# Kernel tuning notes

Hardware: AMD Instinct MI355X
Metric: run time of the kernel (lower is better)

Reference implementation:

```python
"""One inference step (two layers) of a hybrid streaming encoder trunk.

Each layer: RMSNorm -> ONE combined input projection whose columns are split into
  [pooling channels (4 groups x 128) | short-conv B, C, v (3 x 512) | branch gates (2 x D)]
  branch A: multi-scale causal pooling mixer (trailing means over 2/4/8/16 positions minus
            the token, per-group linear map to D/4 each -> D wide, per-channel scale)
  branch B: short gated convolution y_b = W_b(B * dwconv3_causal(C * v)) -> D wide
  merge:    sigmoid(gate_a) * y_a + sigmoid(gate_b) * y_b, then ONE output projection, residual add
  then RMSNorm -> gated ConvFFN: up-projection (2F), causal depthwise width-3 conv,
            silu(gate) * value, down-projection, residual add.
One final RMSNorm.

Inputs:
  x_prompt  (BATCH, SEQ, D_MODEL)          first SEQ frames of new streams (positions 0..SEQ-1)
  x_sample  (DEC_BATCH, DEC_SEQ, D_MODEL)  next frames of running streams (positions PAST_LEN..)
  state_pool (DEPTH, DEC_BATCH, POOL_HIST, POOL_WIDTH)  last 15 pooling-input rows
  state_conv (DEPTH, DEC_BATCH, CONV_K-1, CONV_WIDTH)   last 2 rows of C*v (short-conv input)
  state_ffn  (DEPTH, DEC_BATCH, CONV_K-1, 2*D_FF)       last 2 up-projected FFN rows
  followed by the weights (leading DEPTH axis per layer).

Output tuple:
  (y_prompt   (BATCH, SEQ, D_MODEL),
   y_sample   (DEC_BATCH, DEC_SEQ, D_MODEL),
   pool_prompt (DEPTH, BATCH, POOL_HIST, POOL_WIDTH),
   conv_prompt (DEPTH, BATCH, CONV_K-1, CONV_WIDTH),
   ffn_prompt  (DEPTH, BATCH, CONV_K-1, 2*D_FF),
   pool_sample (DEPTH, DEC_BATCH, POOL_HIST, POOL_WIDTH),
   conv_sample (DEPTH, DEC_BATCH, CONV_K-1, CONV_WIDTH),
   ffn_sample  (DEPTH, DEC_BATCH, CONV_K-1, 2*D_FF))
"""
import jax, jax.numpy as jnp
from jax import lax

D_MODEL = 1024
BATCH = 8
SEQ = 4096
DEPTH = 2
DEC_BATCH = 16
DEC_SEQ = 64
PAST_LEN = 1024

POOL_WINDOWS = (2, 4, 8, 16)
POOL_GROUPS = 4
POOL_GROUP_DIM = 128
POOL_WIDTH = POOL_GROUPS * POOL_GROUP_DIM
POOL_OUT_GROUP = D_MODEL // POOL_GROUPS
POOL_HIST = max(POOL_WINDOWS) - 1
CONV_WIDTH = D_MODEL // 2
CONV_K = 3
N_BRANCH = 2
IN_WIDTH = POOL_WIDTH + 3 * CONV_WIDTH + N_BRANCH * D_MODEL
D_FF = 2816
EPS = 1e-6


def rmsnorm(x, g):
    xf = x.astype(jnp.float32)
    y = xf * lax.rsqrt(jnp.mean(xf * xf, axis=-1, keepdims=True) + EPS)
    return (y * g.astype(jnp.float32)).astype(x.dtype)


def causal_dwconv(u, buf, w):
    """u (B,S,C), buf (B,K-1,C) previous rows, w (K,C). Returns y (B,S,C), new buf."""
    S = u.shape[1]
    ext = jnp.concatenate([buf.astype(u.dtype), u], axis=1)
    y = sum(ext[:, k:k + S] * w[k] for k in range(CONV_K))
    return y, ext[:, -(CONV_K - 1):]


def pool_mixer(u, buf, pos, w_map, scale):
    """Multi-scale trailing-mean pooling minus identity.
    u (B,S,POOL_WIDTH), buf (B,POOL_HIST,POOL_WIDTH), pos (S,) absolute positions."""
    B, S, _ = u.shape
    ext = jnp.concatenate([buf.astype(u.dtype), u], axis=1)
    cs = jnp.cumsum(ext.astype(jnp.float32), axis=1)
    cs = jnp.pad(cs, ((0, 0), (1, 0), (0, 0)))
    outs = []
    for gi, win in enumerate(POOL_WINDOWS):
        sl = slice(gi * POOL_GROUP_DIM, (gi + 1) * POOL_GROUP_DIM)
        hi = cs[:, POOL_HIST + 1:POOL_HIST + 1 + S, sl]
        lo = cs[:, POOL_HIST + 1 - win:POOL_HIST + 1 - win + S, sl]
        cnt = jnp.minimum(win, pos + 1).astype(jnp.float32)[None, :, None]
        outs.append((hi - lo) / cnt)
    pooled = jnp.stack(outs, axis=2)
    mixed = (pooled - u.reshape(B, S, POOL_GROUPS, POOL_GROUP_DIM).astype(jnp.float32)).astype(u.dtype)
    y = jnp.einsum('bsgc,gcd->bsgd', mixed, w_map).reshape(B, S, D_MODEL)
    return y * scale, ext[:, -POOL_HIST:]


def layer(x, pool_buf, conv_buf, ffn_buf, pos, norm_mix_g, w_in, b_gate, w_pool_map,
          pool_scale, conv_w, w_conv_out, w_o, norm_ffn_g, w_up, ffn_conv_w, ffn_conv_b, w_down):
    h = rmsnorm(x, norm_mix_g)
    proj = jnp.einsum('bsd,de->bse', h, w_in)
    o = 0
    u_pool = proj[..., o:o + POOL_WIDTH]; o += POOL_WIDTH
    gb = proj[..., o:o + CONV_WIDTH]; o += CONV_WIDTH
    gc = proj[..., o:o + CONV_WIDTH]; o += CONV_WIDTH
    v = proj[..., o:o + CONV_WIDTH]; o += CONV_WIDTH
    gate_logits = proj[..., o:o + N_BRANCH * D_MODEL] + b_gate
    y_a, new_pool = pool_mixer(u_pool, pool_buf, pos, w_pool_map, pool_scale)
    cv, new_conv = causal_dwconv(gc * v, conv_buf, conv_w)
    y_b = jnp.einsum('bsc,cd->bsd', gb * cv, w_conv_out)
    gates = jax.nn.sigmoid(gate_logits.astype(jnp.float32)).astype(x.dtype)
    merged = gates[..., :D_MODEL] * y_a + gates[..., D_MODEL:] * y_b
    x = x + jnp.einsum('bsd,de->bse', merged, w_o)
    h = rmsnorm(x, norm_ffn_g)
    up = jnp.einsum('bsd,df->bsf', h, w_up)
    upc, new_ffn = causal_dwconv(up, ffn_buf, ffn_conv_w)
    upc = upc + ffn_conv_b
    act = jax.nn.silu(upc[..., D_FF:]) * upc[..., :D_FF]
    x = x + jnp.einsum('bsf,fd->bsd', act, w_down)
    return x, new_pool, new_conv, new_ffn


def setup_inputs(seed: int = 0) -> dict:
    key = jax.random.key(seed)
    ks = jax.random.split(key, 24)
    f32 = jnp.float32
    nrm = lambda k, shape, s: (jax.random.normal(k, shape, f32) * s)
    return {
        "x_prompt": nrm(ks[0], (BATCH, SEQ, D_MODEL), 1.0),
        "x_sample": nrm(ks[1], (DEC_BATCH, DEC_SEQ, D_MODEL), 1.0),
        "state_pool": nrm(ks[2], (DEPTH, DEC_BATCH, POOL_HIST, POOL_WIDTH), 1.0),
        "state_conv": nrm(ks[3], (DEPTH, DEC_BATCH, CONV_K - 1, CONV_WIDTH), 1.0),
        "state_ffn": nrm(ks[4], (DEPTH, DEC_BATCH, CONV_K - 1, 2 * D_FF), 1.0),
        "norm_mix_g": 1.0 + nrm(ks[5], (DEPTH, D_MODEL), 0.05),
        "w_in": nrm(ks[6], (DEPTH, D_MODEL, IN_WIDTH), D_MODEL ** -0.5),
        "b_gate": nrm(ks[7], (DEPTH, N_BRANCH * D_MODEL), 0.05),
        "w_pool_map": nrm(ks[8], (DEPTH, POOL_GROUPS, POOL_GROUP_DIM, POOL_OUT_GROUP), POOL_GROUP_DIM ** -0.5),
        "pool_scale": 1.0 + nrm(ks[9], (DEPTH, D_MODEL), 0.05),
        "conv_w": nrm(ks[10], (DEPTH, CONV_K, CONV_WIDTH), CONV_K ** -0.5),
        "w_conv_out": nrm(ks[11], (DEPTH, CONV_WIDTH, D_MODEL), CONV_WIDTH ** -0.5),
        "w_o": nrm(ks[12], (DEPTH, D_MODEL, D_MODEL), D_MODEL ** -0.5),
        "norm_ffn_g": 1.0 + nrm(ks[13], (DEPTH, D_MODEL), 0.05),
        "w_up": nrm(ks[14], (DEPTH, D_MODEL, 2 * D_FF), D_MODEL ** -0.5),
        "ffn_conv_w": nrm(ks[15], (DEPTH, CONV_K, 2 * D_FF), CONV_K ** -0.5),
        "ffn_conv_b": nrm(ks[16], (DEPTH, 2 * D_FF), 0.02),
        "w_down": nrm(ks[17], (DEPTH, D_FF, D_MODEL), D_FF ** -0.5),
        "final_norm_g": 1.0 + nrm(ks[18], (D_MODEL,), 0.05),
    }


def reference(x_prompt, x_sample, state_pool, state_conv, state_ffn, norm_mix_g, w_in, b_gate,
              w_pool_map, pool_scale, conv_w, w_conv_out, w_o, norm_ffn_g, w_up, ffn_conv_w,
              ffn_conv_b, w_down, final_norm_g):
    S_p = x_prompt.shape[1]
    S_s = x_sample.shape[1]
    pos_p = jnp.arange(S_p, dtype=jnp.int32)
    pos_s = PAST_LEN + jnp.arange(S_s, dtype=jnp.int32)
    zp_pool = jnp.zeros((x_prompt.shape[0], POOL_HIST, POOL_WIDTH), x_prompt.dtype)
    zp_conv = jnp.zeros((x_prompt.shape[0], CONV_K - 1, CONV_WIDTH), x_prompt.dtype)
    zp_ffn = jnp.zeros((x_prompt.shape[0], CONV_K - 1, 2 * D_FF), x_prompt.dtype)

    xp, xs = x_prompt, x_sample
    pp, cp, fp, ps, cs_, fs = [], [], [], [], [], []
    for l in range(DEPTH):
        params = (norm_mix_g[l], w_in[l], b_gate[l], w_pool_map[l], pool_scale[l], conv_w[l],
                  w_conv_out[l], w_o[l], norm_ffn_g[l], w_up[l], ffn_conv_w[l], ffn_conv_b[l], w_down[l])
        xp, a, b, c = layer(xp, zp_pool, zp_conv, zp_ffn, pos_p, *params)
        pp.append(a); cp.append(b); fp.append(c)
        xs, a, b, c = layer(xs, state_pool[l], state_conv[l], state_ffn[l], pos_s, *params)
        ps.append(a); cs_.append(b); fs.append(c)

    y_prompt = rmsnorm(xp, final_norm_g)
    y_sample = rmsnorm(xs, final_norm_g)
    return (y_prompt, y_sample, jnp.stack(pp), jnp.stack(cp), jnp.stack(fp),
            jnp.stack(ps), jnp.stack(cs_), jnp.stack(fs))
```

## Files before the change

kernel.hip:

```cpp
#include <hip/hip_runtime.h>
#include <hip/hip_cooperative_groups.h>
#include <cstdio>
#include <cstdint>
namespace cg = cooperative_groups;

namespace pg8 {
#define PG8_LAS __attribute__((address_space(3)))
typedef unsigned short bf16_t;
typedef short bf16x8 __attribute__((ext_vector_type(8)));
typedef float f32x4 __attribute__((ext_vector_type(4)));
typedef unsigned u32x4 __attribute__((ext_vector_type(4)));
constexpr int BM = 256, BK = 64, HALF = 128, HTB = HALF * BK * 2, STAGE_BYTES = 8 * HTB, NXCD = 8, WGM = 8;

__host__ __device__ __forceinline__ int lds_byte(int r, int c) { const int st = (r >> 4) * 2 + (c >> 5), rr = r & 15, cc = c & 31, ob = rr * 64 + cc * 2; return st * 1024 + (ob ^ (((ob >> 9) & 1) << 5)); }
__host__ __device__ __forceinline__ void stage_rc(int b, int& R, int& C) { const int st = b / 1024, sb = b % 1024, swz = sb ^ (((sb >> 9) & 1) << 5); R = (st >> 1) * 16 + swz / 64; C = (st & 1) * 32 + (swz % 64) / 2; }
__host__ __device__ __forceinline__ int perm32(int rho) { const int n = rho >> 4, i = rho & 15; return 8 * (i >> 2) + 4 * n + (i & 3); }

struct Unit { int pm, pn; };
struct Gemm { const bf16_t* A; const bf16_t* Bt; int M, N, K, lda, apn_shift, apn_bytes; };

struct StaticOrder {
    int nM, nN, nwg, G, c;
    __host__ __device__ void init(int M, int N, int G_, int c_) { nM = M / BM; nN = N / BM; nwg = nM * nN; G = G_; c = c_; }
    __host__ __device__ bool next(int i, Unit& u) const {
// ... 422 lines not shown
                        float yv = bv[e] + wv2[e] * xv, yg = bg[e] + wg2[e] * xg;
                        if (m > 0) {
                            const float pv = x[ai][0][m > 0 ? m - 1 : 0][n][e], pg = x[ai][1][m > 0 ? m - 1 : 0][n][e];
                            asm volatile("s_nop 4\n\t"
                                "v_fmac_f32_dpp %0, %2, %4 row_shr:1 row_mask:0xf bank_mask:0xf bound_ctrl:1\n\t"
                                "v_fmac_f32_dpp %1, %3, %6 row_shr:1 row_mask:0xf bank_mask:0xf bound_ctrl:1\n\t"
                                "v_fmac_f32_dpp %0, %2, %5 row_shr:2 row_mask:0xf bank_mask:0xf bound_ctrl:1\n\t"
                                "v_fmac_f32_dpp %1, %3, %7 row_shr:2 row_mask:0xf bank_mask:0xf bound_ctrl:1\n\t"
                                "v_fmac_f32_dpp %0, %8, %4 row_shl:15 row_mask:0xf bank_mask:0xf bound_ctrl:1\n\t"
                                "v_fmac_f32_dpp %1, %9, %6 row_shl:15 row_mask:0xf bank_mask:0xf bound_ctrl:1\n\t"
                                "v_fmac_f32_dpp %0, %8, %5 row_shl:14 row_mask:0xf bank_mask:0xf bound_ctrl:1\n\t"
                                "v_fmac_f32_dpp %1, %9, %7 row_shl:14 row_mask:0xf bank_mask:0xf bound_ctrl:1"
                                : "+v"(yv), "+v"(yg) : "v"(xv), "v"(xg), "v"(wv1[e]), "v"(wv0[e]), "v"(wg1[e]), "v"(wg0[e]), "v"(pv), "v"(pg));
                        } else {
                            yv += wv1[e] * e1v[e] + wv0[e] * e2v[e]; yg += wg1[e] * e1g[e] + wg0[e] * e2g[e];
                            asm volatile("s_nop 4\n\t"
                                "v_fmac_f32_dpp %0, %2, %4 row_shr:1 row_mask:0xf bank_mask:0xf bound_ctrl:1\n\t"
                                "v_fmac_f32_dpp %1, %3, %6 row_shr:1 row_mask:0xf bank_mask:0xf bound_ctrl:1\n\t"
                                "v_fmac_f32_dpp %0, %2, %5 row_shr:2 row_mask:0xf bank_mask:0xf bound_ctrl:1\n\t"
                                "v_fmac_f32_dpp %1, %3, %7 row_shr:2 row_mask:0xf bank_mask:0xf bound_ctrl:1"
                                : "+v"(yv), "+v"(yg) : "v"(xv), "v"(xg), "v"(wv1[e]), "v"(wv0[e]), "v"(wg1[e]), "v"(wg0[e]));
                        }
                        av[e] = yg * sigmoidf_(yg) * yv;
                    }
                    const unsigned lo = pk2(av[0], av[1]), hi = pk2(av[2], av[3]);
                    if (n == 0) { pk[ai][m][0] = lo; pk[ai][m][1] = hi; }
                    else { u32x4 w; w.x = pk[ai][m][0]; w.y = pk[ai][m][1]; w.z = lo; w.w = hi;
                        *(u32x4*)(ACT + ((size_t)pm * 256 + ai * 128 + wr * 64 + m * 16 + fr) * FF + pn * 128 + lc0) = w; }
                }
            }
        }
    }
};

#define XB_TMO      128
#define XB_XCNT(j)  (256  + 64 * (j))
#define XB_XSUB(j)  (1280 + 64 * (j))
#define XB_XGEN(j)  (2304 + 64 * (j))
#define XB_TOP      3328
#define XB_TOPGEN   3392
#define XCD_BAR_WORDS 3456
#define XB_SPIN_CAP (1u << 18)
__device__ __forceinline__ unsigned xb_ld(unsigned* p)              { return __hip_atomic_load(p, __ATOMIC_RELAXED, __HIP_MEMORY_SCOPE_AGENT); }
__device__ __forceinline__ unsigned xb_add(unsigned* p, unsigned v) { return __hip_atomic_fetch_add(p, v, __ATOMIC_RELAXED, __HIP_MEMORY_SCOPE_AGENT); }
__device__ __forceinline__ unsigned xb_xcc_id() { return (unsigned)__builtin_amdgcn_s_getreg((3 << 11) | 20) & 0xFu; }
#define XB_SPIN(cond, bar) do { unsigned _sp = 0; while (cond) { __builtin_amdgcn_s_sleep(1); \
    if ((++_sp & 255u) == 0u) { if (xb_ld(&(bar)[XB_TMO])) break; if (_sp > XB_SPIN_CAP) { atomicAdd(&(bar)[XB_TMO], 1u); break; } } } } while (0)
struct XcdBarrier { unsigned* bar; unsigned x; volatile LAS unsigned* st; };
__device__ __forceinline__ XcdBarrier xcd_barrier_post(unsigned* bar, volatile LAS unsigned* st) {
    XcdBarrier b; b.bar = bar; b.x = xb_xcc_id(); b.st = st;
    if (threadIdx.x == 0) (void)xb_add(&bar[XB_XCNT(b.x)], 1u);
    return b;
}
__device__ __forceinline__ void xcd_barrier_complete(unsigned* bar, unsigned x, unsigned& nloc, unsigned& nx) {
    const unsigned G = gridDim.x * gridDim.y * gridDim.z;
    unsigned sum, cnt, mine, sp = 0u;
    for (;;) {
        sum = 0u; cnt = 0u; mine = 0u;
#pragma unroll
        for (unsigned j = 0; j < 16; ++j) { const unsigned c = xb_ld(&bar[XB_XCNT(j)]); sum += c; cnt += (c > 0u) ? 1u : 0u; mine = (j == x) ? c : mine; }
        if (sum == G) break;
        __builtin_amdgcn_s_sleep(1);
        if ((++sp & 255u) == 0u) { if (xb_ld(&bar[XB_TMO])) break; if (sp > XB_SPIN_CAP) { atomicAdd(&bar[XB_TMO], 1u); break; } }
    }
    nloc = mine > 0u ? mine : 1u; nx = cnt > 0u ? cnt : 1u;
}
__device__ __forceinline__ void xcd_barrier(const XcdBarrier& b) {
    asm volatile("s_waitcnt vmcnt(0)" ::: "memory");
    __syncthreads();
    if (threadIdx.x == 0) {
        unsigned* bar = b.bar;
        __builtin_amdgcn_s_waitcnt(0);
        unsigned nloc = b.st[0], nx = b.st[1];
        if (nloc == 0u) { xcd_barrier_complete(bar, b.x, nloc, nx); b.st[0] = nloc; b.st[1] = nx; }
        const unsigned old = xb_add(&bar[XB_XSUB(b.x)], 1u);
        const unsigned gen = old / nloc;
        if (old + 1u == (gen + 1u) * nloc) {
            __builtin_amdgcn_fence(__ATOMIC_RELEASE, "agent");
            asm volatile("s_waitcnt vmcnt(0)" ::: "memory");
            const unsigned og = xb_add(&bar[XB_TOP], 1u);
            const unsigned tg = og / nx;
            if (og + 1u == (tg + 1u) * nx) xb_add(&bar[XB_TOPGEN], 1u);
            else XB_SPIN(xb_ld(&bar[XB_TOPGEN]) == tg, bar);
            __builtin_amdgcn_fence(__ATOMIC_ACQUIRE, "agent");
            xb_add(&bar[XB_XGEN(b.x)], 1u);
            asm volatile("s_waitcnt vmcnt(0)" ::: "memory");
        } else {
            XB_SPIN(xb_ld(&bar[XB_XGEN(b.x)]) == gen, bar);
            __builtin_amdgcn_fence(__ATOMIC_ACQUIRE, "agent");
            asm volatile("s_waitcnt vmcnt(0)" ::: "memory");
        }
    }
    __syncthreads();
}


struct Frame {
    LAS unsigned char* lds;
    int tid, lane, wave, G, bid;
};

__device__ __forceinline__ float wave_sum(float v) {
#pragma unroll
    for (int o = 1; o < 64; o <<= 1) v += __shfl_xor(v, o);
    return v;
}

__device__ __forceinline__ void tr_item(const float* W, int ldw, int srccol, int ks0, const float* gs, bf16* WT, int Kd, int dst_row, int kd0, bool zero, LAS float* scr, int lane) {
    if (!zero) {
#pragma unroll 8
        for (int i = 0; i < 32; ++i) { const int kk = 2 * i + (lane >> 5); float v = W[(size_t)(ks0 + kk) * ldw + srccol + (lane & 31)]; if (gs) v *= gs[ks0 + kk]; scr[kk * 33 + (lane & 31)] = v; }
    }
    asm volatile("s_waitcnt lgkmcnt(0)" ::: "memory");
    const int c = lane & 7;
#pragma unroll
    for (int j = 0; j < 4; ++j) { const int n = (lane >> 3) + 8 * j; const LAS float* s = scr + (8 * c) * 33 + n;
        u32x4 o;
        if (zero) { o = (u32x4){0u, 0u, 0u, 0u}; }
        else { o.x = pk2(s[0 * 33], s[1 * 33]); o.y = pk2(s[2 * 33], s[3 * 33]); o.z = pk2(s[4 * 33], s[5 * 33]); o.w = pk2(s[6 * 33], s[7 * 33]); }
        *(u32x4*)(WT + (size_t)(dst_row + n) * Kd + kd0 + 8 * c) = o; }
    asm volatile("s_waitcnt lgkmcnt(0)" ::: "memory");
}

constexpr int I_IN = 16 * 128, I_UP = 16 * 176, I_DN = 44 * 32, I_O = 16 * 32, I_CO = 8 * 32, I_MAP = 128;
constexpr int ITEMS_L = I_IN + I_UP + I_DN + I_O + I_CO + I_MAP;

__device__ __forceinline__ void p0_prologue(const Frame& F, const Args& a) {
    int tid_ = threadIdx.x; asm volatile("" : "+v"(tid_)); const int TID = tid_, LANE = tid_ & 63, WAVE = __builtin_amdgcn_readfirstlane(tid_ >> 6);
    LAS float* scr = (LAS float*)(F.lds + WAVE * 16384);
    const int gw = F.bid * NWAVES + WAVE, NGW = F.G * NWAVES;
    unsigned char* ws = a.ws;
    for (int it = gw; it < 2 * ITEMS_L; it += NGW) {
        const int l = it / ITEMS_L; int r = it % ITEMS_L;
        unsigned char* wl = ws + WS_W + (size_t)l * W_LAYER;
        if (r < I_IN) { const int kb = r / 128, n0 = (r % 128) * 32;
            const int src = (n0 < 1024 || n0 >= 2048) ? n0 : 1024 + 512 * (((n0 - 1024) % 256) / 128) + 128 * ((n0 - 1024) / 256) + (n0 % 128);
            tr_item(a.in[6] + (size_t)l * D * INW, INW, src, kb * 64, a.in[5] + l * D, (bf16*)(wl + WO_IN), D, n0, kb * 64, false, scr, LANE); continue; } r -= I_IN;
        if (r < I_UP) { const int kb = r / 176, n0 = (r % 176) * 32;
            const int src = ((n0 % 256) / 128) * FF + 128 * (n0 / 256) + (n0 % 128);
            tr_item(a.in[14] + (size_t)l * D * FF2, FF2, src, kb * 64, a.in[13] + l * D, (bf16*)(wl + WO_UP), D, n0, kb * 64, false, scr, LANE); continue; } r -= I_UP;
        if (r < I_DN) { const int kb = r / 32, n0 = (r % 32) * 32;
            tr_item(a.in[17] + (size_t)l * FF * D, D, n0, kb * 64, nullptr, (bf16*)(wl + WO_DN), FF, n0, kb * 64, false, scr, LANE); continue; } r -= I_DN;
        if (r < I_O) { const int kb = r / 32, n0 = (r % 32) * 32;
            tr_item(a.in[12] + (size_t)l * D * D, D, n0, kb * 64, nullptr, (bf16*)(wl + WO_O), D, n0, kb * 64, false, scr, LANE); continue; } r -= I_O;
        if (r < I_CO) { const int kb = r / 32, n0 = (r % 32) * 32;
            tr_item(a.in[11] + (size_t)l * CW * D, D, n0, kb * 64, nullptr, (bf16*)(wl + WO_CO), CW, n0, kb * 64, false, scr, LANE); continue; } r -= I_CO;
        { const int g = r / 32, kb = (r % 32) / 8, nb = r % 8; const bool zero = (kb >> 1) != (g & 1);
            tr_item(a.in[8] + (size_t)l * 4 * 128 * 256 + (size_t)g * 128 * 256, 256, nb * 32, (kb & 1) * 64, nullptr, (bf16*)(wl + WO_MAP), 256, g * 256 + nb * 32, kb * 64, zero, scr, LANE); }
    }
    bf16* XB = (bf16*)(ws + WS_XB); float* SSQ = (float*)(ws + WS_SSQ);
    for (int m = gw; m < M; m += NGW) {
        const float* xrow = m < MP ? a.in[0] + (size_t)m * D : a.in[1] + (size_t)(m - MP) * D;
        const f32x4* xr = (const f32x4*)xrow + LANE; f32x4 v[4]; float s = 0.f;
#pragma unroll
        for (int j = 0; j < 4; ++j) { v[j] = xr[64 * j]; s += (v[j].x * v[j].x + v[j].y * v[j].y) + (v[j].z * v[j].z + v[j].w * v[j].w); }
        s = wave_sum(s);
        u32x2* o8 = (u32x2*)(XB + (size_t)m * D) + LANE;
#pragma unroll
        for (int j = 0; j < 4; ++j) { u32x2 w; w.x = pk2(v[j].x, v[j].y); w.y = pk2(v[j].z, v[j].w); o8[64 * j] = w; }
        if (LANE < 16) SSQ[(size_t)m * 16 + LANE] = LANE == 0 ? s : 0.f;
    }
}

constexpr int MIX_RB = 33;
__device__ __forceinline__ void mix_elt(const Frame& F, const Args& a, int l) {
    int tid_ = threadIdx.x; asm volatile("" : "+v"(tid_)); const int TID = tid_;
    unsigned char* ws = a.ws;
    const bf16* UPOOL = (const bf16*)(ws + WS_UPOOL); const bf16* CVIN = (const bf16*)(ws + WS_CVIN); const bf16* GB = (const bf16*)(ws + WS_GB);
    bf16* MIXED = (bf16*)(ws + WS_MIXED); bf16* GBCV = (bf16*)(ws + WS_GBCV);
    const float* spool = a.in[2] + (size_t)l * 16 * 15 * 512; const float* sconv = a.in[3] + (size_t)l * 16 * 2 * 512; const float* cw = a.in[10] + (size_t)l * 3 * 512;
    const int nrb = (M + MIX_RB - 1) / MIX_RB, total = nrb * 128, stride = F.G * NTHR;
    for (int idx = F.bid * NTHR + TID; idx < total; idx += stride) {
        const int rb = idx >> 7, c8 = idx & 127;
        const int r0 = rb * MIX_RB, r1 = (r0 + MIX_RB) < M ? (r0 + MIX_RB) : M;
        if (c8 < 64) {
            const int ch0 = c8 * 8, win = 2 << (c8 >> 4);
            float sum[8], f[8];
            for (int row = r0; row < r1; ++row) {
                const bool samp = row >= MP; int t, sq = 0;
                if (!samp) t = row & 4095; else { const int sr = row - MP; sq = sr >> 6; t = sr & 63; }
                const u32x4 uw = *(const u32x4*)(UPOOL + (size_t)row * 512 + ch0);
                if (row == r0 || t == 0) {
#pragma unroll
                    for (int e = 0; e < 8; ++e) sum[e] = 0.f;
                    for (int j = 1; j < win; ++j) {
                        const int tt = t - j;
                        if (tt >= 0) { const u32x4 w = *(const u32x4*)(UPOOL + (size_t)(row - j) * 512 + ch0); UNPACK8(w, f);
#pragma unroll
                            for (int e = 0; e < 8; ++e) sum[e] += f[e]; }
                        else if (samp) { const float* p = spool + ((size_t)sq * 15 + 15 + tt) * 512 + ch0; const f32x4 p0 = *(const f32x4*)p, p1 = *(const f32x4*)(p + 4);
#pragma unroll
                            for (int e = 0; e < 4; ++e) { sum[e] += p0[e]; sum[4 + e] += p1[e]; } }
                    }
                } else {
                    const int tt = t - win;
                    if (tt >= 0) { const u32x4 w = *(const u32x4*)(UPOOL + (size_t)(row - win) * 512 + ch0); UNPACK8(w, f);
#pragma unroll
                        for (int e = 0; e < 8; ++e) sum[e] -= f[e]; }
                    else if (samp) { const float* p = spool + ((size_t)sq * 15 + 15 + tt) * 512 + ch0; const f32x4 p0 = *(const f32x4*)p, p1 = *(const f32x4*)(p + 4);
#pragma unroll
                        for (int e = 0; e < 4; ++e) { sum[e] -= p0[e]; sum[4 + e] -= p1[e]; } }
                }
                UNPACK8(uw, f);
                const float cnt = samp ? (float)win : (float)(win < t + 1 ? win : t + 1), inv = 1.0f / cnt;
                float o[8];
#pragma unroll
                for (int e = 0; e < 8; ++e) { sum[e] += f[e]; o[e] = sum[e] * inv - f[e]; }
                u32x4 w; w.x = pk2(o[0], o[1]); w.y = pk2(o[2], o[3]); w.z = pk2(o[4], o[5]); w.w = pk2(o[6], o[7]);
                *(u32x4*)(MIXED + (size_t)row * 512 + ch0) = w;
            }
        } else {
            const int ch0 = (c8 - 64) * 8;
            float w0[8], w1[8], w2[8];
#pragma unroll
            for (int h = 0; h < 2; ++h) { const f32x4 a0 = *(const f32x4*)(cw + ch0 + 4 * h), a1 = *(const f32x4*)(cw + 512 + ch0 + 4 * h), a2 = *(const f32x4*)(cw + 1024 + ch0 + 4 * h);
#pragma unroll
                for (int e = 0; e < 4; ++e) { w0[4 * h + e] = a0[e]; w1[4 * h + e] = a1[e]; w2[4 * h + e] = a2[e]; } }
            float x0[8], x1[8], x2[8], gb[8];
#pragma unroll
            for (int e = 0; e < 8; ++e) { x1[e] = 0.f; x2[e] = 0.f; }
            for (int row = r0; row < r1; ++row) {
                const bool samp = row >= MP; int t, sq = 0;
                if (!samp) t = row & 4095; else { const int sr = row - MP; sq = sr >> 6; t = sr & 63; }
                { const u32x4 w = *(const u32x4*)(CVIN + (size_t)row * 512 + ch0); UNPACK8(w, x0); }
                { const u32x4 w = *(const u32x4*)(GB + (size_t)row * 512 + ch0); UNPACK8(w, gb); }
                if (row == r0 || t == 0) {
                    if (t >= 1) { const u32x4 w = *(const u32x4*)(CVIN + (size_t)(row - 1) * 512 + ch0); UNPACK8(w, x1); }
                    else if (samp) { const float* p = sconv + ((size_t)sq * 2 + 1) * 512 + ch0; const f32x4 p0 = *(const f32x4*)p, p1 = *(const f32x4*)(p + 4);
#pragma unroll
                        for (int e = 0; e < 4; ++e) { x1[e] = p0[e]; x1[4 + e] = p1[e]; } }
                    else {
#pragma unroll
                        for (int e = 0; e < 8; ++e) x1[e] = 0.f; }
                    if (t >= 2) { const u32x4 w = *(const u32x4*)(CVIN + (size_t)(row - 2) * 512 + ch0); UNPACK8(w, x2); }
                    else if (samp) { const float* p = sconv + ((size_t)sq * 2 + t) * 512 + ch0; const f32x4 p0 = *(const f32x4*)p, p1 = *(const f32x4*)(p + 4);
#pragma unroll
                        for (int e = 0; e < 4; ++e) { x2[e] = p0[e]; x2[4 + e] = p1[e]; } }
                    else {
#pragma unroll
                        for (int e = 0; e < 8; ++e) x2[e] = 0.f; }
                }
                float o[8];
#pragma unroll
                for (int e = 0; e < 8; ++e) { o[e] = gb[e] * (w0[e] * x2[e] + w1[e] * x1[e] + w2[e] * x0[e]); x2[e] = x1[e]; x1[e] = x0[e]; }
                u32x4 w; w.x = pk2(o[0], o[1]); w.y = pk2(o[2], o[3]); w.z = pk2(o[4], o[5]); w.w = pk2(o[6], o[7]);
                *(u32x4*)(GBCV + (size_t)row * 512 + ch0) = w;
            }
        }
    }
}

__device__ __forceinline__ void ffn_fixup(const Frame& F, const Args& a, int l) {
    int tid_ = threadIdx.x; asm volatile("" : "+v"(tid_)); const int TID = tid_;
    unsigned char* ws = a.ws;
    const float* HALO = (const float*)(ws + WS_HALO); bf16* ACT = (bf16*)(ws + WS_ACT);
    const float* fw = a.in[15] + (size_t)l * 3 * FF2; const float* fb = a.in[16] + (size_t)l * FF2;
    const int total = NTP * 2 * 352, stride = F.G * NTHR;
    for (int idx = F.bid * NTHR + TID; idx < total; idx += stride) {
        const int pm = idx / 704, rem = idx % 704, rr = rem / 352, c8 = rem % 352;
        if ((pm & 15) == 0) continue;
        const int f0 = c8 * 8, pn = f0 >> 7, j0 = f0 & 127;
        float res[2][8];
#pragma unroll
        for (int h = 0; h < 2; ++h) {
            const int pc = pn * 256 + h * 128 + j0, oc = h * FF + f0;
            const float* p0 = HALO + ((size_t)pm * 4 + rr) * FF2 + pc;
            const float* p1 = rr == 1 ? HALO + ((size_t)pm * 4 + 0) * FF2 + pc : HALO + ((size_t)(pm - 1) * 4 + 3) * FF2 + pc;
            const float* p2 = rr == 1 ? HALO + ((size_t)(pm - 1) * 4 + 3) * FF2 + pc : HALO + ((size_t)(pm - 1) * 4 + 2) * FF2 + pc;
#pragma unroll
            for (int q = 0; q < 2; ++q) { const f32x4 x0 = *(const f32x4*)(p0 + 4 * q), x1 = *(const f32x4*)(p1 + 4 * q), x2 = *(const f32x4*)(p2 + 4 * q);
                const f32x4 w0 = *(const f32x4*)(fw + oc + 4 * q), w1 = *(const f32x4*)(fw + FF2 + oc + 4 * q), w2 = *(const f32x4*)(fw + 2 * FF2 + oc + 4 * q), b = *(const f32x4*)(fb + oc + 4 * q);
#pragma unroll
                for (int e = 0; e < 4; ++e) res[h][4 * q + e] = w0[e] * x2[e] + w1[e] * x1[e] + w2[e] * x0[e] + b[e]; }
        }
        float o[8];
#pragma unroll
        for (int e = 0; e < 8; ++e) o[e] = res[1][e] * sigmoidf_(res[1][e]) * res[0][e];
        u32x4 w; w.x = pk2(o[0], o[1]); w.y = pk2(o[2], o[3]); w.z = pk2(o[4], o[5]); w.w = pk2(o[6], o[7]);
        *(u32x4*)(ACT + ((size_t)pm * 256 + rr) * FF + f0) = w;
    }
}

__device__ __forceinline__ void final_norm(const Frame& F, const Args& a) {
    int tid_ = threadIdx.x; asm volatile("" : "+v"(tid_)); const int LANE = tid_ & 63, WAVE = __builtin_amdgcn_readfirstlane(tid_ >> 6);
    const float* SSQ = (const float*)(a.ws + WS_SSQ); const bf16* XB = (const bf16*)(a.ws + WS_XB); const float* g = a.in[18];
    const int gw = F.bid * NWAVES + WAVE, NGW = F.G * NWAVES;
    f32x4 gv[2][2];
#pragma unroll
    for (int j = 0; j < 2; ++j) { gv[j][0] = *(const f32x4*)(g + 512 * j + 8 * LANE); gv[j][1] = *(const f32x4*)(g + 512 * j + 8 * LANE + 4); }
    for (int m = gw; m < M; m += NGW) {
        float s = LANE < 16 ? SSQ[(size_t)m * 16 + LANE] : 0.f;
        s = wave_sum(s);
        const float rs = 1.0f / sqrtf(s * (1.0f / D) + EPS);
        float* orow = a.out + (size_t)m * D;
#pragma unroll
        for (int j = 0; j < 2; ++j) { const u32x4 w = *(const u32x4*)(XB + (size_t)m * D + 512 * j + 8 * LANE); float f[8]; UNPACK8(w, f);
            f32x4 o0, o1;
#pragma unroll
            for (int e = 0; e < 4; ++e) { o0[e] = f[e] * rs * gv[j][0][e]; o1[e] = f[4 + e] * rs * gv[j][1][e]; }
            *(f32x4*)(orow + 512 * j + 8 * LANE) = o0; *(f32x4*)(orow + 512 * j + 8 * LANE + 4) = o1; }
    }
}

__global__ void __launch_bounds__(NTHR, 2) fwd_mega(Args a_unused) {
    extern __shared__ __attribute__((aligned(16))) unsigned char lds_raw[];
    cg::grid_group grid = cg::this_grid();
    KArgs kp = (KArgs)__builtin_amdgcn_kernarg_segment_ptr();
    Frame F;
    F.lds = (LAS unsigned char*)lds_raw;
    F.tid = threadIdx.x; F.lane = F.tid & 63; F.wave = __builtin_amdgcn_readfirstlane(F.tid >> 6);
    F.G = gridDim.x; F.bid = blockIdx.x;
    { const Args a = load_args(kp); unsigned* barw = (unsigned*)a.ws;
      if (blockIdx.x == 0) for (int i = threadIdx.x; i < XCD_BAR_WORDS; i += NTHR) __hip_atomic_store(barw + i, 0u, __ATOMIC_RELAXED, __HIP_MEMORY_SCOPE_AGENT);
      volatile LAS unsigned* bst = (volatile LAS unsigned*)(F.lds + BST_OFF);
      if (threadIdx.x < 4) bst[threadIdx.x] = 0u; }
    __syncthreads();

    if constexpr (PHMASK & 1) { const Args a = load_args(kp); p0_prologue(F, a); }
    if constexpr (PROBE == 2) { __syncthreads(); const Args a = load_args(kp); p0_prologue(F, a); }
    grid.sync();
    { const Args a = load_args(kp); (void)xcd_barrier_post((unsigned*)a.ws, (volatile LAS unsigned*)(F.lds + BST_OFF)); }
#define GRID_BAR() do { const Args a_ = load_args(kp); XcdBarrier b_; b_.bar = (unsigned*)a_.ws; b_.x = xb_xcc_id(); b_.st = (volatile LAS unsigned*)(F.lds + BST_OFF); xcd_barrier(b_); } while (0)

#pragma unroll 1
    for (int l = 0; l < 2; ++l) {
        if constexpr (PHMASK & 2) {
            const Args a = load_args(kp); unsigned char* ws = a.ws; unsigned char* wl = ws + WS_W + (size_t)l * W_LAYER;
            pg8::Gemm g{(const bf16*)(ws + WS_XB), (const bf16*)(wl + WO_IN), M, INW, D, D, 0, 0}; pg8::StaticOrder S; S.init(M, INW, F.G, F.bid);
            EpiProj E{kp, l};
            pg8::gemm_phase<EpiProj, pg8::StaticOrder, true, true>(F.lds, g, S, E);
            if constexpr (PROBE == 4) { __syncthreads(); pg8::gemm_phase<EpiProj, pg8::StaticOrder, true, true>(F.lds, g, S, E); }
            if constexpr (PROBE == 8) { __syncthreads(); EpiNull EN{(float*)(ws + WS_HALO)}; pg8::gemm_phase<EpiNull, pg8::StaticOrder, true, true>(F.lds, g, S, EN); }
        }
        GRID_BAR();
_Pragma("unroll 1")
        for (int rep = 0; rep < (PROBE == 3 ? 2 : 1); ++rep) { const Args a = load_args(kp); mix_elt(F, a, l); }
        GRID_BAR();
        if constexpr (PHMASK & 8) {
            const Args a = load_args(kp); unsigned char* ws = a.ws; unsigned char* wl = ws + WS_W + (size_t)l * W_LAYER;
            pg8::Gemm g{(const bf16*)(ws + WS_MIXED), (const bf16*)(wl + WO_MAP), M, D, 256, PW, 1, 512}; pg8::StaticOrder S; S.init(M, D, F.G, F.bid);
            EpiMA E{(const bf16*)(ws + WS_SA), (bf16*)(ws + WS_MA)};
            pg8::gemm_phase<EpiMA, pg8::StaticOrder, true, true>(F.lds, g, S, E);
        }
        if constexpr (PHMASK & 16) {
            const Args a = load_args(kp); unsigned char* ws = a.ws; unsigned char* wl = ws + WS_W + (size_t)l * W_LAYER;
            pg8::Gemm g{(const bf16*)(ws + WS_GBCV), (const bf16*)(wl + WO_CO), M, D, CW, CW, 0, 0}; pg8::StaticOrder S; S.init(M, D, F.G, F.bid);
            EpiMerge E{(const bf16*)(ws + WS_SB), (bf16*)(ws + WS_MA)};
            pg8::gemm_phase<EpiMerge, pg8::StaticOrder, true, true>(F.lds, g, S, E);
        }
        GRID_BAR();
        if constexpr (PHMASK & 32) {
            const Args a = load_args(kp); unsigned char* ws = a.ws; unsigned char* wl = ws + WS_W + (size_t)l * W_LAYER;
            pg8::Gemm g{(const bf16*)(ws + WS_MA), (const bf16*)(wl + WO_O), M, D, D, D, 0, 0}; pg8::StaticOrder S; S.init(M, D, F.G, F.bid);
            EpiRes E{(bf16*)(ws + WS_XB), (float*)(ws + WS_SSQ)};
            pg8::gemm_phase<EpiRes, pg8::StaticOrder, true, true>(F.lds, g, S, E);
        }
        GRID_BAR();
        if constexpr (PHMASK & 64) {
            const Args a = load_args(kp); unsigned char* ws = a.ws; unsigned char* wl = ws + WS_W + (size_t)l * W_LAYER;
            pg8::Gemm g{(const bf16*)(ws + WS_XB), (const bf16*)(wl + WO_UP), M, FF2, D, D, 0, 0}; pg8::StaticOrder S; S.init(M, FF2, F.G, F.bid);
            EpiUpAct E{kp, F.lds + EX_OFF, l};
            pg8::gemm_phase<EpiUpAct, pg8::StaticOrder, true, true>(F.lds, g, S, E);
            if constexpr (PROBE == 5) { __syncthreads(); pg8::gemm_phase<EpiUpAct, pg8::StaticOrder, true, true>(F.lds, g, S, E); }
        }
        GRID_BAR();
        if constexpr (PHMASK & 128) { const Args a = load_args(kp); ffn_fixup(F, a, l); }
        GRID_BAR();
        if constexpr (PHMASK & 256) {
            const Args a = load_args(kp); unsigned char* ws = a.ws; unsigned char* wl = ws + WS_W + (size_t)l * W_LAYER;
            pg8::Gemm g{(const bf16*)(ws + WS_ACT), (const bf16*)(wl + WO_DN), M, D, FF, FF, 0, 0}; pg8::StaticOrder S; S.init(M, D, F.G, F.bid);
            EpiRes E{(bf16*)(ws + WS_XB), (float*)(ws + WS_SSQ)};
            pg8::gemm_phase<EpiRes, pg8::StaticOrder, true, true>(F.lds, g, S, E);
        }
        GRID_BAR();
    }
    if constexpr (PHMASK & 512) { const Args a = load_args(kp); final_norm(F, a); }
    if constexpr (PROBE == 1) { for (int i = 0; i < 16; ++i) GRID_BAR(); }
}

extern "C" void kernel_launch(void* const* d_in, const int* in_sizes, int n_in, void* d_out, int out_size, void* d_ws, size_t ws_size, hipStream_t stream) {
    static int grid = 0;
    if (grid == 0) {
        if (n_in != 19 || in_sizes[0] != MP * D || (size_t)out_size != O_END || ws_size < WS_END) {
            fprintf(stderr, "kernel_launch: unexpected shapes: n_in %d in0 %d out %d ws %zu (need %zu)\n", n_in, n_in > 0 ? in_sizes[0] : -1, out_size, ws_size, (size_t)WS_END); grid = -1; return; }
        int dev = 0, cus = 0, per_cu = 0;
        hipGetDevice(&dev); hipDeviceGetAttribute(&cus, hipDeviceAttributeMultiprocessorCount, dev);
        if (hipFuncSetAttribute((const void*)fwd_mega, hipFuncAttributeMaxDynamicSharedMemorySize, LDS_BYTES) != hipSuccess) { fprintf(stderr, "kernel_launch: hipFuncSetAttribute failed\n"); grid = -1; return; }
        if (hipOccupancyMaxActiveBlocksPerMultiprocessor(&per_cu, (const void*)fwd_mega, NTHR, LDS_BYTES) != hipSuccess || per_cu < 1) { fprintf(stderr, "kernel_launch: occupancy query says %d\n", per_cu); per_cu = 1; }
        (void)hipGetLastError();
        grid = cus;
    }
    if (grid < 0) return;
    Args a{};
    for (int i = 0; i < 19; ++i) a.in[i] = (const float*)d_in[i];
    a.out = (float*)d_out; a.ws = (unsigned char*)d_ws;
    void* args[] = {&a};
    hipError_t e = hipLaunchCooperativeKernel((const void*)fwd_mega, dim3(grid), dim3(NTHR), args, LDS_BYTES, stream);
    if (e != hipSuccess) fprintf(stderr, "cooperative launch failed: %s (grid %d)\n", hipGetErrorString(e), grid);
}
```

Measured before the change: 2.521 ms.

## Split N=1024 GEMMs into prompt-only tiled GEMM plus small MFMA kernel for decode rows

For the four D-wide GEMM phases (pool map, conv-out merge, output projection, FFN down), the main 256x256 tiled GEMM now covers only the prompt rows (MP). The 1024 decode rows are handled by a new small_gemm routine using direct global loads and 16x16x32 MFMAs over 32x128 tiles, with the matching epilogues and sum-of-squares written inline. This avoids running the large tile schedule over the small decode block. The cost is uncached, non-LDS global loads with repeated weight reads per tile, and the extra tiles are spread over the grid after the main phase.

New measurement: 2.514 ms. No clear change (-0.3%).

```diff
diff --git a/kernel.hip b/kernel.hip
--- a/kernel.hip
+++ b/kernel.hip
@@ -748,6 +748,44 @@
     }
 }
 
+template <int MODE>
+__device__ __forceinline__ void small_gemm(const Frame& F, const bf16* A, int lda, int grp_cols, const bf16* Bt, int K, const bf16* G0, bf16* O, float* ssq) {
+    int tid_ = threadIdx.x; asm volatile("" : "+v"(tid_)); const int TID = tid_, LANE = tid_ & 63, WAVE = __builtin_amdgcn_readfirstlane(tid_ >> 6);
+    const int rb = WAVE >> 2, cg = WAVE & 3, fr = LANE & 15, fq = LANE >> 4;
+    LAS float* red = (LAS float*)(F.lds + EX_OFF);
+    for (int T = F.bid; T < 256; T += F.G) {
+        const int tr = T >> 3, tc = T & 7;
+        const int row = MP + tr * 32 + rb * 16 + fr, c0 = tc * 128 + cg * 32;
+        const bf16* ap = A + (size_t)row * lda + (grp_cols ? (tc >> 2) * grp_cols : 0) + 8 * fq;
+        const bf16* bp0 = Bt + (size_t)(c0 + fr) * K + 8 * fq; const bf16* bp1 = bp0 + (size_t)16 * K;
+        f32x4 acc0 = (f32x4){0.f, 0.f, 0.f, 0.f}, acc1 = acc0;
+#pragma unroll 8
+        for (int k = 0; k < K; k += 32) {
+            const pg8::bf16x8 a = *(const pg8::bf16x8*)(ap + k), b0 = *(const pg8::bf16x8*)(bp0 + k), b1 = *(const pg8::bf16x8*)(bp1 + k);
+            acc0 = __builtin_amdgcn_mfma_f32_16x16x32_bf16(b0, a, acc0, 0, 0, 0);
+            acc1 = __builtin_amdgcn_mfma_f32_16x16x32_bf16(b1, a, acc1, 0, 0, 0);
+        }
+        float ssum = 0.f;
+#pragma unroll
+        for (int n2 = 0; n2 < 2; ++n2) {
+            const f32x4 av = n2 ? acc1 : acc0; const size_t o = (size_t)row * D + c0 + 16 * n2 + 4 * fq;
+            if (MODE == 0) { const u32x2 g = *(const u32x2*)(G0 + o); u32x2 w; w.x = pk2(av[0] * bf_lo(g.x), av[1] * bf_hi(g.x)); w.y = pk2(av[2] * bf_lo(g.y), av[3] * bf_hi(g.y)); *(u32x2*)(O + o) = w; }
+            else if (MODE == 1) { const u32x2 g = *(const u32x2*)(G0 + o); const u32x2 q = *(const u32x2*)(O + o); u32x2 w;
+                w.x = pk2(av[0] * bf_lo(g.x) + bf_lo(q.x), av[1] * bf_hi(g.x) + bf_hi(q.x)); w.y = pk2(av[2] * bf_lo(g.y) + bf_lo(q.y), av[3] * bf_hi(g.y) + bf_hi(q.y)); *(u32x2*)(O + o) = w; }
+            else { const u32x2 q = *(const u32x2*)(O + o); u32x2 w; w.x = pk2(av[0] + bf_lo(q.x), av[1] + bf_hi(q.x)); w.y = pk2(av[2] + bf_lo(q.y), av[3] + bf_hi(q.y)); *(u32x2*)(O + o) = w;
+                const float g0 = bf_lo(w.x), g1 = bf_hi(w.x), g2 = bf_lo(w.y), g3 = bf_hi(w.y); ssum += (g0 * g0 + g1 * g1) + (g2 * g2 + g3 * g3); }
+        }
+        if (MODE == 2) {
+            ssum += __shfl_xor(ssum, 16); ssum += __shfl_xor(ssum, 32);
+            __syncthreads();
+            if (fq == 0) red[WAVE * 16 + fr] = ssum;
+            __syncthreads();
+            if (TID < 32) { const int b = TID >> 4, r = TID & 15; const float t = (red[(b * 4 + 0) * 16 + r] + red[(b * 4 + 1) * 16 + r]) + (red[(b * 4 + 2) * 16 + r] + red[(b * 4 + 3) * 16 + r]);
+                float* sp = ssq + (size_t)(MP + tr * 32 + TID) * 16; sp[tc] = t; if (tc == 0) { *(f32x4*)(sp + 8) = (f32x4){0.f, 0.f, 0.f, 0.f}; *(f32x4*)(sp + 12) = (f32x4){0.f, 0.f, 0.f, 0.f}; } }
+        }
+    }
+}
+
 __global__ void __launch_bounds__(NTHR, 2) fwd_mega(Args a_unused) {
     extern __shared__ __attribute__((aligned(16))) unsigned char lds_raw[];
     cg::grid_group grid = cg::this_grid();
@@ -784,22 +822,25 @@
         GRID_BAR();
         if constexpr (PHMASK & 8) {
             const Args a = load_args(kp); unsigned char* ws = a.ws; unsigned char* wl = ws + WS_W + (size_t)l * W_LAYER;
-            pg8::Gemm g{(const bf16*)(ws + WS_MIXED), (const bf16*)(wl + WO_MAP), M, D, 256, PW, 1, 512}; pg8::StaticOrder S; S.init(M, D, F.G, F.bid);
+            pg8::Gemm g{(const bf16*)(ws + WS_MIXED), (const bf16*)(wl + WO_MAP), MP, D, 256, PW, 1, 512}; pg8::StaticOrder S; S.init(MP, D, F.G, F.bid);
             EpiMA E{(const bf16*)(ws + WS_SA), (bf16*)(ws + WS_MA)};
             pg8::gemm_phase<EpiMA, pg8::StaticOrder, true, true>(F.lds, g, S, E);
+            small_gemm<0>(F, (const bf16*)(ws + WS_MIXED), PW, 256, (const bf16*)(wl + WO_MAP), 256, (const bf16*)(ws + WS_SA), (bf16*)(ws + WS_MA), nullptr);
         }
         if constexpr (PHMASK & 16) {
             const Args a = load_args(kp); unsigned char* ws = a.ws; unsigned char* wl = ws + WS_W + (size_t)l * W_LAYER;
-            pg8::Gemm g{(const bf16*)(ws + WS_GBCV), (const bf16*)(wl + WO_CO), M, D, CW, CW, 0, 0}; pg8::StaticOrder S; S.init(M, D, F.G, F.bid);
+            pg8::Gemm g{(const bf16*)(ws + WS_GBCV), (const bf16*)(wl + WO_CO), MP, D, CW, CW, 0, 0}; pg8::StaticOrder S; S.init(MP, D, F.G, F.bid);
             EpiMerge E{(const bf16*)(ws + WS_SB), (bf16*)(ws + WS_MA)};
             pg8::gemm_phase<EpiMerge, pg8::StaticOrder, true, true>(F.lds, g, S, E);
+            small_gemm<1>(F, (const bf16*)(ws + WS_GBCV), CW, 0, (const bf16*)(wl + WO_CO), CW, (const bf16*)(ws + WS_SB), (bf16*)(ws + WS_MA), nullptr);
         }
         GRID_BAR();
         if constexpr (PHMASK & 32) {
             const Args a = load_args(kp); unsigned char* ws = a.ws; unsigned char* wl = ws + WS_W + (size_t)l * W_LAYER;
-            pg8::Gemm g{(const bf16*)(ws + WS_MA), (const bf16*)(wl + WO_O), M, D, D, D, 0, 0}; pg8::StaticOrder S; S.init(M, D, F.G, F.bid);
+            pg8::Gemm g{(const bf16*)(ws + WS_MA), (const bf16*)(wl + WO_O), MP, D, D, D, 0, 0}; pg8::StaticOrder S; S.init(MP, D, F.G, F.bid);
             EpiRes E{(bf16*)(ws + WS_XB), (float*)(ws + WS_SSQ)};
             pg8::gemm_phase<EpiRes, pg8::StaticOrder, true, true>(F.lds, g, S, E);
+            small_gemm<2>(F, (const bf16*)(ws + WS_MA), D, 0, (const bf16*)(wl + WO_O), D, nullptr, (bf16*)(ws + WS_XB), (float*)(ws + WS_SSQ));
         }
         GRID_BAR();
         if constexpr (PHMASK & 64) {
@@ -814,9 +855,10 @@
         GRID_BAR();
         if constexpr (PHMASK & 256) {
             const Args a = load_args(kp); unsigned char* ws = a.ws; unsigned char* wl = ws + WS_W + (size_t)l * W_LAYER;
-            pg8::Gemm g{(const bf16*)(ws + WS_ACT), (const bf16*)(wl + WO_DN), M, D, FF, FF, 0, 0}; pg8::StaticOrder S; S.init(M, D, F.G, F.bid);
+            pg8::Gemm g{(const bf16*)(ws + WS_ACT), (const bf16*)(wl + WO_DN), MP, D, FF, FF, 0, 0}; pg8::StaticOrder S; S.init(MP, D, F.G, F.bid);
             EpiRes E{(bf16*)(ws + WS_XB), (float*)(ws + WS_SSQ)};
             pg8::gemm_phase<EpiRes, pg8::StaticOrder, true, true>(F.lds, g, S, E);
+            small_gemm<2>(F, (const bf16*)(ws + WS_ACT), FF, 0, (const bf16*)(wl + WO_DN), FF, nullptr, (bf16*)(ws + WS_XB), (float*)(ws + WS_SSQ));
         }
         GRID_BAR();
     }
```
